# Optimization experiments

Measured on AMD Instinct MI355X. Metric: run time of the kernel, lower is better.

The kernel has to match this reference:

```python
import jax, jax.numpy as jnp
from jax import lax

D_MODEL = 2048
BATCH = 4
SEQ = 2048
DEPTH = 1
DEC_BATCH = 128
DEC_SEQ = 8

MIX_WIDTH = D_MODEL
C_CONV = MIX_WIDTH // 2
CONV_WIDTH = 31
RWKV_HEAD_DIM = 64
RWKV_WIDTH = MIX_WIDTH - C_CONV
RWKV_HEADS = RWKV_WIDTH // RWKV_HEAD_DIM
DECAY_LORA = 96
A_LORA = 96
GATE_LORA = 256
N_RWKV_COLS = 3 * RWKV_WIDTH + DECAY_LORA + A_LORA + GATE_LORA
N_IN_COLS = 2 * C_CONV + N_RWKV_COLS
N_MEM = 256
XA_HEADS = 4
XA_HEAD_DIM = D_MODEL // XA_HEADS
D_FF = 11 * D_MODEL // 4
FFN_CONV_WIDTH = 3
RMS_EPS = 1e-6
LN_EPS = 1e-5
GN_EPS = 64e-5


def rms_norm(x, g):
    xf = x.astype(jnp.float32)
    y = xf * lax.rsqrt(jnp.mean(xf * xf, axis=-1, keepdims=True) + RMS_EPS)
    return (y * g.astype(jnp.float32)).astype(x.dtype)


def layer_norm(x, g, b):
    xf = x.astype(jnp.float32)
    mu = jnp.mean(xf, axis=-1, keepdims=True)
    var = jnp.mean(jnp.square(xf - mu), axis=-1, keepdims=True)
    y = (xf - mu) * lax.rsqrt(var + LN_EPS) * g.astype(jnp.float32) + b.astype(jnp.float32)
    return y.astype(x.dtype)


def causal_dwconv(u, past, w, bias):
    k = w.shape[0]
    t = u.shape[1]
    full = jnp.concatenate([past.astype(u.dtype), u], axis=1)
    wf = w.astype(jnp.float32)
    acc = bias.astype(jnp.float32)
    for j in range(k):
        acc = acc + full[:, j:j + t].astype(jnp.float32) * wf[j]
    return acc.astype(u.dtype), full[:, t:]


def wkv_step(S, inp):
    r, w, k, v, a, b = inp
    sa = jnp.einsum('bhij,bhj->bhi', S, a)
    S = S * w[:, :, None, :] + sa[..., None] * b[:, :, None, :] + v[..., None] * k[:, :, None, :]
    y = jnp.einsum('bhij,bhj->bhi', S, r)
    return S, y


def rwkv7_mix(xs, wkv, p):
    f32 = jnp.float32
    b_, t_ = xs.shape[:2]
    W = RWKV_WIDTH
    heads = lambda z: z.reshape(b_, t_, RWKV_HEADS, RWKV_HEAD_DIM)
    r = xs[..., :W].astype(f32)
    k = xs[..., W:2 * W].astype(f32)
    v = xs[..., 2 * W:3 * W].astype(f32)
    o = 3 * W
    wd = xs[..., o:o + DECAY_LORA]
    ad = xs[..., o + DECAY_LORA:o + DECAY_LORA + A_LORA]
    gd = xs[..., o + DECAY_LORA + A_LORA:]
    w_log = -jax.nn.softplus(-(p['w0'] + jnp.tanh(wd) @ p['w_lora']).astype(f32)) - 0.5
    decay = jnp.exp(-jnp.exp(w_log))
    a = jax.nn.sigmoid((p['a0'] + ad @ p['a_lora']).astype(f32))
    g = (jax.nn.sigmoid(gd) @ p['g_lora']).astype(f32)
    kk = heads(k * p['k_k'].astype(f32))
    kk = kk / jnp.maximum(jnp.sqrt(jnp.sum(kk * kk, axis=-1, keepdims=True)), 1e-12)
    k = k * (1.0 + (a - 1.0) * p['k_a'].astype(f32))
    rh, kh, vh, ah = heads(r), heads(k), heads(v), heads(a)
    seq = tuple(jnp.moveaxis(z, 1, 0) for z in (rh, heads(decay), kh, vh, -kk, kk * ah))
    S_new, ys = lax.scan(wkv_step, wkv.astype(f32), seq)
    y = jnp.moveaxis(ys, 0, 1)
    mu = jnp.mean(y, axis=-1, keepdims=True)
    var = jnp.mean(jnp.square(y - mu), axis=-1, keepdims=True)
    yn = ((y - mu) * lax.rsqrt(var + GN_EPS)).reshape(b_, t_, W)
    yn = yn * p['ln_x_g'].astype(f32) + p['ln_x_b'].astype(f32)
    bonus = jnp.sum(rh * kh * heads(jnp.broadcast_to(p['r_k'].astype(f32), r.shape)), axis=-1, keepdims=True) * vh
    out = (yn + bonus.reshape(b_, t_, W)) * g
    return out.astype(xs.dtype), S_new


def memory_kv(mem, p):
    b_ = mem.shape[0]
    m = rms_norm(mem, p['norm_mem'])
    k = (m @ p['w_k']).reshape(b_, N_MEM, XA_HEADS, XA_HEAD_DIM)
    v = (m @ p['w_v']).reshape(b_, N_MEM, XA_HEADS, XA_HEAD_DIM)
    return k, v


def trunk_layer(x, mem_k, mem_v, conv_buf, shift, wkv, ffn_buf, p):
    b_, t_ = x.shape[:2]
    h = rms_norm(x, p['norm_mix_pre'])
    proj = h @ p['w_in']
    glu = proj[..., :C_CONV] * jax.nn.sigmoid(proj[..., C_CONV:2 * C_CONV])
    cv, new_conv = causal_dwconv(glu, conv_buf, p['conv_dw'], p['conv_dw_b'])
    cv = jax.nn.silu(layer_norm(cv, p['conv_ln_g'], p['conv_ln_b']))
    pr = proj[..., 2 * C_CONV:]
    prev = jnp.concatenate([shift[:, None].astype(pr.dtype), pr[:, :-1]], axis=1)
    xs = pr + (prev - pr) * p['rwkv_mu']
    new_shift = pr[:, -1]
    rw, new_wkv = rwkv7_mix(xs, wkv, p)
    mix = jnp.concatenate([cv, rw.astype(cv.dtype)], axis=-1) @ p['w_out']
    x = x + rms_norm(mix, p['norm_mix_post'])
    h = rms_norm(x, p['norm_xa_pre'])
    q = (h @ p['w_q']).reshape(b_, t_, XA_HEADS, XA_HEAD_DIM)
    s = jnp.einsum('bthd,bmhd->bhtm', q, mem_k.astype(q.dtype)).astype(jnp.float32) * (XA_HEAD_DIM ** -0.5)
    attn = jax.nn.softmax(s, axis=-1).astype(x.dtype)
    o = jnp.einsum('bhtm,bmhd->bthd', attn, mem_v.astype(x.dtype)).reshape(b_, t_, XA_HEADS * XA_HEAD_DIM)
    x = x + rms_norm(o @ p['w_o'], p['norm_xa_post'])
    h = rms_norm(x, p['norm_ffn_pre'])
    up = h @ p['w_up']
    uc, new_ffn = causal_dwconv(up, ffn_buf, p['ffn_dw'], p['ffn_dw_b'])
    act = jax.nn.silu(uc[..., :D_FF]) * uc[..., D_FF:]
    x = x + rms_norm(act @ p['w_down'], p['norm_ffn_post'])
    return x, new_conv, new_shift, new_wkv, new_ffn


def setup_inputs(seed: int = 0) -> dict:
    key = jax.random.key(seed)
    ks = iter(jax.random.split(key, 64))
    nrm = lambda shape, s=1.0: jax.random.normal(next(ks), shape, jnp.float32) * s
    gain = lambda n: 1.0 + nrm((DEPTH, n), 0.05)
    L = DEPTH
    return {
        'x_prompt': nrm((BATCH, SEQ, D_MODEL)),
        'x_sample': nrm((DEC_BATCH, DEC_SEQ, D_MODEL)),
        'cache_mem_k': nrm((L, DEC_BATCH, N_MEM, XA_HEADS, XA_HEAD_DIM)),
        'cache_mem_v': nrm((L, DEC_BATCH, N_MEM, XA_HEADS, XA_HEAD_DIM)),
        'state_conv': nrm((L, DEC_BATCH, CONV_WIDTH - 1, C_CONV), 0.5),
        'state_shift': nrm((L, DEC_BATCH, N_RWKV_COLS)),
        'state_wkv': nrm((L, DEC_BATCH, RWKV_HEADS, RWKV_HEAD_DIM, RWKV_HEAD_DIM), 0.1),
        'state_ffn': nrm((L, DEC_BATCH, FFN_CONV_WIDTH - 1, 2 * D_FF)),
        'mem_prompt': nrm((BATCH, N_MEM, D_MODEL)),
        'norm_mix_pre': gain(D_MODEL),
        'w_in': nrm((L, D_MODEL, N_IN_COLS), D_MODEL ** -0.5),
        'conv_dw': nrm((L, CONV_WIDTH, C_CONV), CONV_WIDTH ** -0.5),
        'conv_dw_b': nrm((L, C_CONV), 0.02),
        'conv_ln_g': gain(C_CONV),
        'conv_ln_b': nrm((L, C_CONV), 0.02),
        'rwkv_mu': jax.random.uniform(next(ks), (L, N_RWKV_COLS), jnp.float32),
        'w0': jax.random.uniform(next(ks), (L, RWKV_WIDTH), jnp.float32, -6.0, 1.0),
        'w_lora': nrm((L, DECAY_LORA, RWKV_WIDTH), 0.1 * DECAY_LORA ** -0.5),
        'a0': nrm((L, RWKV_WIDTH), 0.1),
        'a_lora': nrm((L, A_LORA, RWKV_WIDTH), 0.1 * A_LORA ** -0.5),
        'g_lora': nrm((L, GATE_LORA, RWKV_WIDTH), GATE_LORA ** -0.5),
        'k_k': 0.85 + nrm((L, RWKV_WIDTH), 0.05),
        'k_a': 1.0 + nrm((L, RWKV_WIDTH), 0.05),
        'r_k': nrm((L, RWKV_WIDTH), 0.1),
        'ln_x_g': gain(RWKV_WIDTH),
        'ln_x_b': nrm((L, RWKV_WIDTH), 0.02),
        'w_out': nrm((L, MIX_WIDTH, D_MODEL), MIX_WIDTH ** -0.5),
        'norm_mix_post': gain(D_MODEL),
        'norm_xa_pre': gain(D_MODEL),
        'norm_mem': gain(D_MODEL),
        'w_q': nrm((L, D_MODEL, XA_HEADS * XA_HEAD_DIM), D_MODEL ** -0.5),
        'w_k': nrm((L, D_MODEL, XA_HEADS * XA_HEAD_DIM), D_MODEL ** -0.5),
        'w_v': nrm((L, D_MODEL, XA_HEADS * XA_HEAD_DIM), D_MODEL ** -0.5),
        'w_o': nrm((L, XA_HEADS * XA_HEAD_DIM, D_MODEL), (XA_HEADS * XA_HEAD_DIM) ** -0.5),
        'norm_xa_post': gain(D_MODEL),
        'norm_ffn_pre': gain(D_MODEL),
        'w_up': nrm((L, D_MODEL, 2 * D_FF), D_MODEL ** -0.5),
        'ffn_dw': nrm((L, FFN_CONV_WIDTH, 2 * D_FF), FFN_CONV_WIDTH ** -0.5),
        'ffn_dw_b': nrm((L, 2 * D_FF), 0.02),
        'w_down': nrm((L, D_FF, D_MODEL), D_FF ** -0.5),
        'norm_ffn_post': gain(D_MODEL),
    }


def reference(x_prompt, x_sample, cache_mem_k, cache_mem_v, state_conv, state_shift, state_wkv, state_ffn,
              mem_prompt, norm_mix_pre, w_in, conv_dw, conv_dw_b, conv_ln_g, conv_ln_b, rwkv_mu, w0, w_lora,
              a0, a_lora, g_lora, k_k, k_a, r_k, ln_x_g, ln_x_b, w_out, norm_mix_post, norm_xa_pre, norm_mem,
              w_q, w_k, w_v, w_o, norm_xa_post, norm_ffn_pre, w_up, ffn_dw, ffn_dw_b, w_down, norm_ffn_post):
    bp = x_prompt.shape[0]
    dt = x_prompt.dtype
    yp, ys = x_prompt, x_sample
    conv_p, conv_s, shift_p, shift_s, wkv_p, wkv_s, ffn_p, ffn_s, memk_p, memv_p = ([] for _ in range(10))
    for l in range(DEPTH):
        p = {'norm_mix_pre': norm_mix_pre[l], 'w_in': w_in[l], 'conv_dw': conv_dw[l], 'conv_dw_b': conv_dw_b[l],
             'conv_ln_g': conv_ln_g[l], 'conv_ln_b': conv_ln_b[l], 'rwkv_mu': rwkv_mu[l], 'w0': w0[l],
             'w_lora': w_lora[l], 'a0': a0[l], 'a_lora': a_lora[l], 'g_lora': g_lora[l], 'k_k': k_k[l],
             'k_a': k_a[l], 'r_k': r_k[l], 'ln_x_g': ln_x_g[l], 'ln_x_b': ln_x_b[l], 'w_out': w_out[l],
             'norm_mix_post': norm_mix_post[l], 'norm_xa_pre': norm_xa_pre[l], 'norm_mem': norm_mem[l],
             'w_q': w_q[l], 'w_k': w_k[l], 'w_v': w_v[l], 'w_o': w_o[l], 'norm_xa_post': norm_xa_post[l],
             'norm_ffn_pre': norm_ffn_pre[l], 'w_up': w_up[l], 'ffn_dw': ffn_dw[l], 'ffn_dw_b': ffn_dw_b[l],
             'w_down': w_down[l], 'norm_ffn_post': norm_ffn_post[l]}
        mk, mv = memory_kv(mem_prompt, p)
        yp, c1, s1, w1, f1 = trunk_layer(
            yp, mk, mv,
            jnp.zeros((bp, CONV_WIDTH - 1, C_CONV), dt),
            jnp.zeros((bp, N_RWKV_COLS), dt),
            jnp.zeros((bp, RWKV_HEADS, RWKV_HEAD_DIM, RWKV_HEAD_DIM), jnp.float32),
            jnp.zeros((bp, FFN_CONV_WIDTH - 1, 2 * D_FF), dt), p)
        ys, c2, s2, w2, f2 = trunk_layer(ys, cache_mem_k[l], cache_mem_v[l], state_conv[l], state_shift[l],
                                         state_wkv[l], state_ffn[l], p)
        conv_p.append(c1); conv_s.append(c2); shift_p.append(s1); shift_s.append(s2)
        wkv_p.append(w1); wkv_s.append(w2); ffn_p.append(f1); ffn_s.append(f2)
        memk_p.append(mk); memv_p.append(mv)
    return (yp, ys, jnp.stack(conv_p), jnp.stack(conv_s), jnp.stack(shift_p), jnp.stack(shift_s),
            jnp.stack(wkv_p), jnp.stack(wkv_s), jnp.stack(ffn_p), jnp.stack(ffn_s),
            jnp.stack(memk_p), jnp.stack(memv_p))
```

## Files before the change

### kernel.hip

```cpp
#include <hip/hip_runtime.h>
#include <hip/hip_cooperative_groups.h>
#include <cstdio>
#include <cstdint>
namespace cg = cooperative_groups;
constexpr int D = 2048, MP = 8192, MS = 1024, M = MP + MS, SEQ = 2048, TS = 8, NBP = 4, NBS = 128;
constexpr int CC = 1024, CW = 31, RW = 1024, RH = 16, HD = 64;
constexpr int NRC = 3520, NRCP = 3584, NINP = 5632;
constexpr int NMEM = 256, XH = 4, XD = 512, DFF = 5632, DFF2 = 11264;
namespace pg8 {
#define PG8_LAS __attribute__((address_space(3)))
typedef unsigned short bf16_t;
typedef short bf16x8 __attribute__((ext_vector_type(8)));
typedef float f32x4 __attribute__((ext_vector_type(4)));
typedef unsigned u32x4 __attribute__((ext_vector_type(4)));
constexpr int BM = 256, BK = 64, HALF = 128, HTB = HALF * BK * 2  , STAGE_BYTES = 8 * HTB, NXCD = 8, WGM = 8;

__host__ __device__ __forceinline__ int lds_byte(int r, int c) { const int st = (r >> 4) * 2 + (c >> 5), rr = r & 15, cc = c & 31, ob = rr * 64 + cc * 2; return st * 1024 + (ob ^ (((ob >> 9) & 1) << 5)); }
__host__ __device__ __forceinline__ void stage_rc(int b, int& R, int& C) { const int st = b / 1024, sb = b % 1024, swz = sb ^ (((sb >> 9) & 1) << 5); R = (st >> 1) * 16 + swz / 64; C = (st & 1) * 32 + (swz % 64) / 2; }
__host__ __device__ __forceinline__ int perm32(int rho) { const int n = rho >> 4, i = rho & 15; return 8 * (i >> 2) + 4 * n + (i & 3); }

struct Unit { int pm, pn; };
struct Gemm { const bf16_t* A; const bf16_t* Bt; int M, N, K; };

struct StaticOrder {
// ... 455 lines not shown
    { const f32x4* s = (const f32x4*)inp(P, I_SCONV); f32x4* d = (f32x4*)(P.out + O_CS);
      for (int i = gt; i < NBS * 22 * 256; i += ngt) { const int b = i / (22 * 256), r = i - b * (22 * 256); d[(size_t)b * 30 * 256 + r] = s[(size_t)b * 30 * 256 + 8 * 256 + r]; } }
}

template <int R>
__device__ __forceinline__ void conv_task(const Params& P, const Ctx& C, LAS unsigned char* lds, int grow0  , int t0  , int sb  ) {
    unsigned char* ws = wsbase(P);
    const bf16* glu = (const bf16*)(ws + WS_GLU);
    LAS unsigned* st = (LAS unsigned*)lds;
    LAS float* red = (LAS float*)(lds + 98304);
    constexpr int NR = R + 30;
    const float* sconv = inp(P, I_SCONV); const float* cdw = inp(P, I_CDW);
    for (int p = C.tid; p < NR * 128; p += NT) {
        const int rr = p >> 7, ch = p & 127; const int t = t0 - 30 + rr;
        v4u v = (v4u){0u, 0u, 0u, 0u};
        if (t >= 0) v = *(const v4u*)(glu + (size_t)(grow0 - 30 + rr) * CC + ch * 8);
        else if (sb >= 0) { const float* s = sconv + ((size_t)sb * 30 + rr) * CC + ch * 8;
            const f32x4 a = *(const f32x4*)s, b = *(const f32x4*)(s + 4); v.x = pk2(a[0], a[1]); v.y = pk2(a[2], a[3]); v.z = pk2(b[0], b[1]); v.w = pk2(b[2], b[3]); }
        *(LAS v4u*)(st + rr * 512 + ch * 4) = v;
    }
    const int c = 2 * C.tid;
    f32x2 w[31];
#pragma unroll
    for (int j = 0; j < 31; ++j) w[j] = *(const f32x2*)(cdw + j * CC + c);
    const f32x2 bias = *(const f32x2*)(inp(P, I_CDWB) + c);
    f32x2 acc[R];
#pragma unroll
    for (int r = 0; r < R; ++r) acc[r] = bias;
    __syncthreads();
#pragma unroll
    for (int rr = 0; rr < NR; ++rr) {
        if ((rr & 3) == 0) asm volatile("" ::: "memory");
        const unsigned u = st[rr * 512 + C.tid]; const float x0 = bflo(u), x1 = bfhi(u);
#pragma unroll
        for (int r = 0; r < R; ++r) { const int j = rr - r; if (j >= 0 && j < 31) { acc[r][0] += x0 * w[j][0]; acc[r][1] += x1 * w[j][1]; } }
    }
    float s[R];
#pragma unroll
    for (int r = 0; r < R; ++r) s[r] = wave_sum(acc[r][0] + acc[r][1]);
    if (C.lane == 0) {
#pragma unroll
        for (int r = 0; r < R; ++r) red[C.wave * 16 + r] = s[r]; }
    __syncthreads();
    float mean[R];
#pragma unroll
    for (int r = 0; r < R; ++r) { float t = 0.f;
#pragma unroll
        for (int wv = 0; wv < 8; ++wv) t += red[wv * 16 + r];
        mean[r] = t * (1.0f / 1024.0f); }
    __syncthreads();
#pragma unroll
    for (int r = 0; r < R; ++r) { const float d0 = acc[r][0] - mean[r], d1 = acc[r][1] - mean[r]; acc[r][0] = d0; acc[r][1] = d1; s[r] = wave_sum(d0 * d0 + d1 * d1); }
    if (C.lane == 0) {
#pragma unroll
        for (int r = 0; r < R; ++r) red[C.wave * 16 + r] = s[r]; }
    __syncthreads();
    const f32x2 lg = *(const f32x2*)(inp(P, I_CLNG) + c), lb = *(const f32x2*)(inp(P, I_CLNB) + c);
    bf16* a2 = (bf16*)(ws + WS_A2);
#pragma unroll
    for (int r = 0; r < R; ++r) { float t = 0.f;
#pragma unroll
        for (int wv = 0; wv < 8; ++wv) t += red[wv * 16 + r];
        const float rstd = rsqrtf(t * (1.0f / 1024.0f) + 1e-5f);
        float y0 = acc[r][0] * rstd * lg[0] + lb[0], y1 = acc[r][1] * rstd * lg[1] + lb[1];
        y0 = y0 * sigm(y0); y1 = y1 * sigm(y1);
        *(unsigned*)(a2 + (size_t)(grow0 + r) * D + c) = pk2(y0, y1); }
    __syncthreads();
}

#define XS8(cp_, pp_, mp_, off_, xs_) do { const v4u cu_ = *(const v4u*)((cp_) + (off_)); const v4u pu_ = *(const v4u*)((pp_) + (off_)); \
        const f32x4 m0_ = *(const f32x4*)((mp_) + (off_)), m1_ = *(const f32x4*)((mp_) + (off_) + 4); float c_, p_; \
        c_ = bflo(cu_.x); p_ = bflo(pu_.x); xs_[0] = c_ + (p_ - c_) * m0_[0]; c_ = bfhi(cu_.x); p_ = bfhi(pu_.x); xs_[1] = c_ + (p_ - c_) * m0_[1]; \
        c_ = bflo(cu_.y); p_ = bflo(pu_.y); xs_[2] = c_ + (p_ - c_) * m0_[2]; c_ = bfhi(cu_.y); p_ = bfhi(pu_.y); xs_[3] = c_ + (p_ - c_) * m0_[3]; \
        c_ = bflo(cu_.z); p_ = bflo(pu_.z); xs_[4] = c_ + (p_ - c_) * m1_[0]; c_ = bfhi(cu_.z); p_ = bfhi(pu_.z); xs_[5] = c_ + (p_ - c_) * m1_[1]; \
        c_ = bflo(cu_.w); p_ = bflo(pu_.w); xs_[6] = c_ + (p_ - c_) * m1_[2]; c_ = bfhi(cu_.w); p_ = bfhi(pu_.w); xs_[7] = c_ + (p_ - c_) * m1_[3]; } while (0)
#define XS4(cp_, pp_, mp_, off_, xs_) do { const v2u cu_ = *(const v2u*)((cp_) + (off_)); const v2u pu_ = *(const v2u*)((pp_) + (off_)); const f32x4 m0_ = *(const f32x4*)((mp_) + (off_)); float c_, p_; \
        c_ = bflo(cu_.x); p_ = bflo(pu_.x); xs_[0] = c_ + (p_ - c_) * m0_[0]; c_ = bfhi(cu_.x); p_ = bfhi(pu_.x); xs_[1] = c_ + (p_ - c_) * m0_[1]; \
        c_ = bflo(cu_.y); p_ = bflo(pu_.y); xs_[2] = c_ + (p_ - c_) * m0_[2]; c_ = bfhi(cu_.y); p_ = bfhi(pu_.y); xs_[3] = c_ + (p_ - c_) * m0_[3]; } while (0)
__device__ __forceinline__ bf16x8 pack8(const float (&x)[8]) {
    v4u o; o.x = pk2(x[0], x[1]); o.y = pk2(x[2], x[3]); o.z = pk2(x[4], x[5]); o.w = pk2(x[6], x[7]);
    return __builtin_bit_cast(bf16x8, o);
}
__device__ __forceinline__ float tanh_fast(float x) { return 1.0f - 2.0f / (1.0f + __expf(2.0f * x)); }
template <int NH>
__device__ __forceinline__ void prep_wave(const Params& P, int rowbase, int hbase, int lane) {
    const int fr = lane & 15, fq = lane >> 4, row = rowbase + fr;
    unsigned char* ws = wsbase(P);
    const bf16* curp = (const bf16*)(ws + WS_PR) + (size_t)row * NRCP;
    const bf16* prvp = curp - NRCP;
    if (row < MP) { if ((row & (SEQ - 1)) == 0) prvp = (const bf16*)(ws + WS_SHB) + (size_t)NBS * NRCP; }
    else { const int rs = row - MP; if ((rs & 7) == 0) prvp = (const bf16*)(ws + WS_SHB) + (size_t)(rs >> 3) * NRCP; }
    const float* mup = inp(P, I_MU); const float* pkk = inp(P, I_KK); const float* pa0 = inp(P, I_A0); const float* pw0 = inp(P, I_W0); const float* pka = inp(P, I_KA); const float* prk = inp(P, I_RK);
    bf16x8 Aw[3], Aa[3], Ag[8];
    {   const bf16* c8 = curp + 3072 + 8 * fq; const bf16* p8 = prvp + 3072 + 8 * fq; const float* m8 = mup + 3072 + 8 * fq;
#pragma unroll
        for (int s = 0; s < 3; ++s) { float xs[8]; XS8(c8, p8, m8, 32 * s, xs);
#pragma unroll
            for (int e = 0; e < 8; ++e) xs[e] = tanh_fast(xs[e]);
            Aw[s] = pack8(xs); }
#pragma unroll
        for (int s = 0; s < 3; ++s) { float xs[8]; XS8(c8, p8, m8, 96 + 32 * s, xs); Aa[s] = pack8(xs); }
        asm volatile("" ::: "memory");
#pragma unroll
        for (int s = 0; s < 8; ++s) { if (s == 4) asm volatile("" ::: "memory");
            float xs[8]; XS8(c8, p8, m8, 192 + 32 * s, xs);
#pragma unroll
            for (int e = 0; e < 8; ++e) xs[e] = sigm(xs[e]);
            Ag[s] = pack8(xs); }
        asm volatile("" ::: "memory");
    }
    constexpr size_t SS = SB_STRIDE / 2;
    const f32x4 z4 = (f32x4){0.f, 0.f, 0.f, 0.f};
    const int c00 = hbase * 64 + 4 * fq;
    const bf16* c4 = curp + c00; const bf16* p4 = prvp + c00; const float* m4 = mup + c00;
    const float* qkk = pkk + c00; const float* qa0 = pa0 + c00; const float* qw0 = pw0 + c00; const float* qka = pka + c00; const float* qrk = prk + c00;
    const bf16* lw = (const bf16*)(ws + WS_LW) + (size_t)(hbase * 64 + fr) * 96 + 8 * fq; const bf16* la = (const bf16*)(ws + WS_LA) + (size_t)(hbase * 64 + fr) * 96 + 8 * fq;
    const bf16* lg = (const bf16*)(ws + WS_LG) + (size_t)(hbase * 64 + fr) * 256 + 8 * fq;
    bf16* sb = (bf16*)(ws + WS_SI) + (size_t)row * RW + c00; float* sw = (float*)(ws + WS_SW) + (size_t)row * RW + c00; bf16* gb = (bf16*)(ws + WS_G) + (size_t)row * RW + c00;
    float* bonp = (float*)(ws + WS_BON) + (size_t)row * RH + hbase;
#pragma unroll 1
    for (int hh = 0; hh < NH; ++hh) {
        float ss = 0.f;
#pragma unroll
        for (int nt = 0; nt < 4; ++nt) {
            float xk0[4]; XS4(c4, p4, m4, 1024 + 16 * nt, xk0);
            const f32x4 kkw = *(const f32x4*)(qkk + 16 * nt);
#pragma unroll
            for (int e = 0; e < 4; ++e) { const float t = xk0[e] * kkw[e]; ss += t * t; }
        }
        ss += __shfl_xor(ss, 16); ss += __shfl_xor(ss, 32);
        const float inv = 1.0f / fmaxf(sqrtf(ss), 1e-12f);
        float bon = 0.f;
#pragma unroll
        for (int nt = 0; nt < 4; ++nt) {
            asm volatile("" ::: "memory");
            f32x4 accW = z4, accA = z4, accG = z4;
            {   const bf16* lwn = lw + nt * (16 * 96); const bf16* lan = la + nt * (16 * 96); bf16x8 bw[3], ba[3];
#pragma unroll
                for (int s = 0; s < 3; ++s) { bw[s] = *(const bf16x8*)(lwn + 32 * s); ba[s] = *(const bf16x8*)(lan + 32 * s); }
#pragma unroll
                for (int s = 0; s < 3; ++s) { accW = __builtin_amdgcn_mfma_f32_16x16x32_bf16(bw[s], Aw[s], accW, 0, 0, 0); accA = __builtin_amdgcn_mfma_f32_16x16x32_bf16(ba[s], Aa[s], accA, 0, 0, 0); } }
            {   const bf16* lgn = lg + nt * (16 * 256); bf16x8 bg[8];
#pragma unroll
                for (int s = 0; s < 8; ++s) bg[s] = *(const bf16x8*)(lgn + 32 * s);
#pragma unroll
                for (int s = 0; s < 8; ++s) accG = __builtin_amdgcn_mfma_f32_16x16x32_bf16(bg[s], Ag[s], accG, 0, 0, 0); }
            float xr[4], xv[4], xkk[4];
            XS4(c4, p4, m4, 16 * nt, xr); XS4(c4, p4, m4, 1024 + 16 * nt, xkk); XS4(c4 + 2048, p4 + 2048, m4 + 2048, 16 * nt, xv);
            const f32x4 w0 = *(const f32x4*)(qw0 + 16 * nt), ka = *(const f32x4*)(qka + 16 * nt), rk = *(const f32x4*)(qrk + 16 * nt);
            const f32x4 kkw = *(const f32x4*)(qkk + 16 * nt), a0 = *(const f32x4*)(qa0 + 16 * nt);
            f32x4 vw; float vk[4], va[4], vb[4];
#pragma unroll
            for (int e = 0; e < 4; ++e) {
                const float ee = 0.6065306597126334f * sigm(w0[e] + accW[e]);
                vw[e] = __expf(-ee);
                const float a = sigm(a0[e] + accA[e]);
                const float kn = xkk[e] * kkw[e] * inv;
                const float k2 = xkk[e] * (1.0f + (a - 1.0f) * ka[e]);
                vk[e] = k2; va[e] = -kn; vb[e] = kn * a;
                bon += xr[e] * k2 * rk[e];
            }
            bf16* so = sb + 16 * nt;
            *(v2u*)(so + 0 * SS) = (v2u){pk2(xr[0], xr[1]), pk2(xr[2], xr[3])};
            *(v2u*)(so + 1 * SS) = (v2u){pk2(vk[0], vk[1]), pk2(vk[2], vk[3])};
            *(v2u*)(so + 2 * SS) = (v2u){pk2(xv[0], xv[1]), pk2(xv[2], xv[3])};
            *(v2u*)(so + 3 * SS) = (v2u){pk2(va[0], va[1]), pk2(va[2], va[3])};
            *(v2u*)(so + 4 * SS) = (v2u){pk2(vb[0], vb[1]), pk2(vb[2], vb[3])};
            *(f32x4*)(sw + 16 * nt) = vw;
            *(v2u*)(gb + 16 * nt) = (v2u){pk2(accG[0], accG[1]), pk2(accG[2], accG[3])};
        }
        bon += __shfl_xor(bon, 16); bon += __shfl_xor(bon, 32);
        if (fq == 0) bonp[hh] = bon;
        c4 += 64; p4 += 64; m4 += 64; qkk += 64; qa0 += 64; qw0 += 64; qka += 64; qrk += 64; lw += 64 * 96; la += 64 * 96; lg += 64 * 256; sb += 64; sw += 64; gb += 64;
    }
}

constexpr int TC = 32, STEPF = 5 * 64 + 16, STEPQ = STEPF / 4, CHUNKQ = TC * STEPQ;
template <int CTRL> __device__ __forceinline__ float dppf(float x) { return __builtin_bit_cast(float, __builtin_amdgcn_update_dpp(0, __builtin_bit_cast(int, x), CTRL, 0xF, 0xF, true)); }
__device__ __forceinline__ float allred16(float x) {
    x += dppf<0xB1>(x);
    x += dppf<0x4E>(x);
    x += dppf<0x141>(x);
    x += dppf<0x140>(x);
    return x;
}
#define SCAN_BAR() do { asm volatile("s_waitcnt lgkmcnt(0)" ::: "memory"); __builtin_amdgcn_s_barrier(); asm volatile("" ::: "memory"); } while (0)
#define SCAN_STEP(S01, S23, r4, w4, k4, a4, b4, v, yout) do { \
        f32x2 p2 = S01 * (f32x2){a4[0], a4[1]}; p2 = S23 * (f32x2){a4[2], a4[3]} + p2; \
        const float sa = allred16(p2[0] + p2[1]); const f32x2 sa2 = (f32x2){sa, sa}, v2 = (f32x2){v, v}; \
        f32x2 t01 = v2 * (f32x2){k4[0], k4[1]}, t23 = v2 * (f32x2){k4[2], k4[3]}; \
        t01 = sa2 * (f32x2){b4[0], b4[1]} + t01; t23 = sa2 * (f32x2){b4[2], b4[3]} + t23; \
        S01 = S01 * (f32x2){w4[0], w4[1]} + t01; S23 = S23 * (f32x2){w4[2], w4[3]} + t23; \
        f32x2 q2 = S01 * (f32x2){r4[0], r4[1]}; q2 = S23 * (f32x2){r4[2], r4[3]} + q2; \
        yout = allred16(q2[0] + q2[1]); } while (0)
__device__ __forceinline__ void scan_prompt(const Params& P, const Ctx& C, LAS unsigned char* lds, int chain, int rb) {
    unsigned char* ws = wsbase(P);
    const int b = chain >> 4, h = chain & 15, m0 = b * SEQ;
    LAS float* buf = (LAS float*)lds;
    constexpr int NCH = SEQ / TC;
    if (C.wave >= 4) {
        const int ht = C.tid - 256;
        const bf16* SB = (const bf16*)(ws + WS_SI); constexpr size_t SBS = SB_STRIDE / 2; const float* SW = (const float*)(ws + WS_SW);
        v4u stg[7];
#define SCAN_HLOAD(ck_) do { int htl = ht; asm volatile("" : "+v"(htl)); _Pragma("unroll") for (int q = 0; q < 7; ++q) { const int ip = htl + q * 256; if (ip < TC * 50) { const int t = ip / 50, p = ip - t * 50; \
            const size_t rowo = (size_t)(m0 + (ck_) * TC + t) * RW + h * 64; const void* src; \
            if (p < 32) { const int g = p >> 3; const int arr = g == 0 ? 0 : g == 1 ? 1 : g == 2 ? 3 : 4; src = SB + arr * SBS + rowo + 8 * (p & 7); } \
            else if (p < 34) src = SB + 2 * SBS + rowo + rb * 16 + 8 * (p - 32); \
            else src = SW + rowo + 4 * (p - 34); \
            stg[q] = *(const v4u*)src; } } } while (0)
#define SCAN_HWRITE(ck_) do { int htl = ht; asm volatile("" : "+v"(htl)); LAS float* dbase = buf + ((ck_) & 1) * (TC * STEPF); _Pragma("unroll") for (int q = 0; q < 7; ++q) { const int ip = htl + q * 256; if (ip < TC * 50) { const int t = ip / 50, p = ip - t * 50; \
            LAS float* d = dbase + t * STEPF; \
            if (p >= 34) *(LAS v4u*)(d + 64 + 4 * (p - 34)) = stg[q]; \
            else { const int g = p >> 3; const int off = p < 32 ? (g == 0 ? 0 : g == 1 ? 128 : g == 2 ? 192 : 256) + 8 * (p & 7) : 320 + 8 * (p - 32); \
                const v4u u = stg[q]; \
                *(LAS v4u*)(d + off) = (v4u){u.x << 16, u.x & 0xffff0000u, u.y << 16, u.y & 0xffff0000u}; \
                *(LAS v4u*)(d + off + 4) = (v4u){u.z << 16, u.z & 0xffff0000u, u.w << 16, u.w & 0xffff0000u}; } } } } while (0)
        SCAN_HLOAD(0); SCAN_HWRITE(0); SCAN_HLOAD(1);
        SCAN_BAR();
        for (int ck = 0; ck < NCH; ++ck) {
            if (ck + 1 < NCH) SCAN_HWRITE(ck + 1);
            if (ck + 2 < NCH) SCAN_HLOAD(ck + 2);
            SCAN_BAR();
        }
#undef SCAN_HLOAD
#undef SCAN_HWRITE
    } else {
        float* Y = (float*)(ws + WS_Y);
        const int rowl = C.lane >> 4, cl = C.lane & 15, irow = rb * 16 + C.wave * 4 + rowl;
        f32x2 S01 = (f32x2){0.f, 0.f}, S23 = (f32x2){0.f, 0.f};
        float yk = 0.f;
        SCAN_BAR();
        for (int ck = 0; ck < NCH; ++ck) {
            const LAS float* cb = buf + (ck & 1) * (TC * STEPF);
            f32x4 r4 = *(const LAS f32x4*)(cb + 0 * 64 + 4 * cl), w4 = *(const LAS f32x4*)(cb + 1 * 64 + 4 * cl), k4 = *(const LAS f32x4*)(cb + 2 * 64 + 4 * cl);
            f32x4 a4 = *(const LAS f32x4*)(cb + 3 * 64 + 4 * cl), b4 = *(const LAS f32x4*)(cb + 4 * 64 + 4 * cl); float v = cb[320 + C.wave * 4 + rowl];
#pragma unroll 4
            for (int t = 0; t < TC; ++t) {
                const LAS float* nb = cb + (t + 1 < TC ? t + 1 : t) * STEPF;
                const f32x4 nr = *(const LAS f32x4*)(nb + 0 * 64 + 4 * cl), nw = *(const LAS f32x4*)(nb + 1 * 64 + 4 * cl), nk = *(const LAS f32x4*)(nb + 2 * 64 + 4 * cl);
                const f32x4 na = *(const LAS f32x4*)(nb + 3 * 64 + 4 * cl), nbb = *(const LAS f32x4*)(nb + 4 * 64 + 4 * cl); const float nv = nb[320 + C.wave * 4 + rowl];
                float y; SCAN_STEP(S01, S23, r4, w4, k4, a4, b4, v, y);
                yk = (cl == (t & 15)) ? y : yk;
                if ((t & 15) == 15) Y[(size_t)(m0 + ck * TC + (t & ~15) + cl) * RW + h * 64 + irow] = yk;
                r4 = nr; w4 = nw; k4 = nk; a4 = na; b4 = nbb; v = nv;
            }
            SCAN_BAR();
        }
        float* so = P.out + O_WP + ((size_t)chain * 64 + irow) * 64 + 4 * cl;
        *(f32x4*)so = (f32x4){S01[0], S01[1], S23[0], S23[1]};
    }
    __syncthreads();
}
__device__ __forceinline__ f32x4 ld_bf4(const bf16* p) { const v2u u = *(const v2u*)p; return (f32x4){bflo(u.x), bfhi(u.x), bflo(u.y), bfhi(u.y)}; }
__device__ __forceinline__ void scan_sample(const Params& P, const Ctx& C, const float* swkv, int chain, int half) {
    unsigned char* ws = wsbase(P);
    const int b = chain >> 4, h = chain & 15, m0 = MP + 8 * b;
    const bf16* ub = (const bf16*)(ws + WS_SI) + (size_t)m0 * RW + h * 64; constexpr size_t SBS = SB_STRIDE / 2;
// ... 208 lines not shown
        int row0, nrow, sb = -1, t0;
        if (run < 256) { row0 = run * 32; nrow = 32; t0 = row0 & (SEQ - 1); } else { sb = run - 256; row0 = MP + 8 * sb; nrow = 8; t0 = 0; }
        float w[2][3][8], bs[2][8];
#pragma unroll
        for (int hf = 0; hf < 2; ++hf) {
#pragma unroll
            for (int j = 0; j < 3; ++j) { const f32x4 a = *(const f32x4*)(FW + j * DFF2 + hf * DFF + c), b2 = *(const f32x4*)(FW + j * DFF2 + hf * DFF + c + 4);
                w[hf][j][0] = a[0]; w[hf][j][1] = a[1]; w[hf][j][2] = a[2]; w[hf][j][3] = a[3]; w[hf][j][4] = b2[0]; w[hf][j][5] = b2[1]; w[hf][j][6] = b2[2]; w[hf][j][7] = b2[3]; }
            const f32x4 a = *(const f32x4*)(FB + hf * DFF + c), b2 = *(const f32x4*)(FB + hf * DFF + c + 4);
            bs[hf][0] = a[0]; bs[hf][1] = a[1]; bs[hf][2] = a[2]; bs[hf][3] = a[3]; bs[hf][4] = b2[0]; bs[hf][5] = b2[1]; bs[hf][6] = b2[2]; bs[hf][7] = b2[3];
        }
        float xm2[2][8], xm1[2][8];
#pragma unroll
        for (int hf = 0; hf < 2; ++hf) {
            if (sb >= 0) { const float* s = SF + (size_t)sb * 2 * DFF2 + hf * DFF + c;
                const f32x4 a = *(const f32x4*)s, b2 = *(const f32x4*)(s + 4), a1 = *(const f32x4*)(s + DFF2), b1 = *(const f32x4*)(s + DFF2 + 4);
                xm2[hf][0] = a[0]; xm2[hf][1] = a[1]; xm2[hf][2] = a[2]; xm2[hf][3] = a[3]; xm2[hf][4] = b2[0]; xm2[hf][5] = b2[1]; xm2[hf][6] = b2[2]; xm2[hf][7] = b2[3];
                xm1[hf][0] = a1[0]; xm1[hf][1] = a1[1]; xm1[hf][2] = a1[2]; xm1[hf][3] = a1[3]; xm1[hf][4] = b1[0]; xm1[hf][5] = b1[1]; xm1[hf][6] = b1[2]; xm1[hf][7] = b1[3]; }
            else if (t0 > 0) { unpack8(*(const v4u*)(UP + (size_t)(row0 - 2) * DFF2 + hf * DFF + c), xm2[hf]); unpack8(*(const v4u*)(UP + (size_t)(row0 - 1) * DFF2 + hf * DFF + c), xm1[hf]); }
            else {
#pragma unroll
                for (int e = 0; e < 8; ++e) { xm2[hf][e] = 0.f; xm1[hf][e] = 0.f; } }
        }
        for (int r0 = 0; r0 < nrow; r0 += 4) {
            v4u u[4][2];
#pragma unroll
            for (int i = 0; i < 4; ++i) { u[i][0] = *(const v4u*)(UP + (size_t)(row0 + r0 + i) * DFF2 + c); u[i][1] = *(const v4u*)(UP + (size_t)(row0 + r0 + i) * DFF2 + DFF + c); }
#pragma unroll
            for (int i = 0; i < 4; ++i) {
                float x[2][8], uc[2][8];
                unpack8(u[i][0], x[0]); unpack8(u[i][1], x[1]);
#pragma unroll
                for (int hf = 0; hf < 2; ++hf)
#pragma unroll
                    for (int e = 0; e < 8; ++e) { uc[hf][e] = bs[hf][e] + w[hf][0][e] * xm2[hf][e] + w[hf][1][e] * xm1[hf][e] + w[hf][2][e] * x[hf][e]; xm2[hf][e] = xm1[hf][e]; xm1[hf][e] = x[hf][e]; }
                float a[8];
#pragma unroll
                for (int e = 0; e < 8; ++e) a[e] = uc[0][e] * sigm(uc[0][e]) * uc[1][e];
                v4u o; o.x = pk2(a[0], a[1]); o.y = pk2(a[2], a[3]); o.z = pk2(a[4], a[5]); o.w = pk2(a[6], a[7]);
                *(v4u*)(ACT + (size_t)(row0 + r0 + i) * DFF + c) = o;
            }
        }
    }
}

template <bool COOP>
__global__ void __launch_bounds__(NT, 2) mega(Params P) {
    extern __shared__ __attribute__((aligned(16))) unsigned char lds_raw[];
    LAS unsigned char* lds = (LAS unsigned char*)lds_raw;
    Ctx C0; C0.tid = threadIdx.x; C0.lane = C0.tid & 63; C0.wave = __builtin_amdgcn_readfirstlane(C0.tid >> 6); C0.bid = blockIdx.x; C0.G = gridDim.x;
    C0.gw = C0.bid * 8 + C0.wave; C0.NGW = C0.G * 8;
    const int lo = P.ph_lo, hi = P.ph_hi;
    if (threadIdx.x < 4) ((LAS unsigned*)(lds + MISC_OFF))[threadIdx.x] = 0u;
    __syncthreads();
    XcdBarrier xbar; xbar.bar = nullptr; xbar.x = 0; xbar.st = nullptr;
    if constexpr (COOP) xbar = xcd_barrier_post((unsigned*)P.ws, (volatile LAS unsigned*)(lds + MISC_OFF));
#ifndef MK_ONLY
#define MK_ONLY -1
#endif
#define IN(k) ((MK_ONLY < 0 || MK_ONLY == (k)) && lo <= (k) && (k) < hi)
#define PH_CTX() Ctx C = C0; unsigned char* ws = wsbase(P); (void)ws; asm volatile("" : "+v"(C.tid), "+v"(C.lane), "+s"(C.wave), "+s"(C.gw), "+s"(C.bid))
#ifndef MK_REPMASK
#define MK_REPMASK 0
#endif
#define NREP(k) (((MK_REPMASK >> (k)) & 1) ? 2 : 1)
#define SEAM(k) do { if constexpr (COOP) { if (IN(k) && IN((k) + 1)) { if ((k) == 0) cg::this_grid().sync(); else xcd_barrier(xbar); } } } while (0)

    for (int rep_ = 0; rep_ < NREP(0); ++rep_) if (IN(0)) { PH_CTX(); p0_prologue(P, C, lds); __syncthreads(); }
    SEAM(0);
    for (int rep_ = 0; rep_ < NREP(1); ++rep_) if (IN(1)) { PH_CTX();
        { pg8::Gemm g{(const pg8::bf16_t*)(ws + WS_HB), (const pg8::bf16_t*)(ws + WS_WIN), M, NINP, D}; pg8::StaticOrder S; S.init(M, NINP, C.G, C.bid);
          pg8::EpiIn E{(pg8::bf16_t*)(ws + WS_GLU), (pg8::bf16_t*)(ws + WS_PR), P.out + O_CP, P.out + O_CS, P.out + O_SP, P.out + O_SS};
          pg8::gemm_phase<pg8::EpiIn, pg8::StaticOrder, PG8_ALIGN, PG8_SP2>(lds, g, S, E); }
        { pg8::Gemm g{(const pg8::bf16_t*)(ws + WS_MB), (const pg8::bf16_t*)(ws + WS_WKV), 1024, 4096, D}; pg8::StaticOrder S; S.init(1024, 4096, C.G, (C.bid + C.G - 24) % C.G);
          pg8::EpiKV E{P.out + O_MK, P.out + O_MV, (pg8::bf16_t*)(ws + WS_KB), (pg8::bf16_t*)(ws + WS_VT)};
          pg8::gemm_phase<pg8::EpiKV, pg8::StaticOrder, PG8_ALIGN, PG8_SP2>(lds, g, S, E); }
    }
    SEAM(1);
    for (int rep_ = 0; rep_ < NREP(2); ++rep_) if (IN(2)) { PH_CTX();
        SUBREP(0) for (int tk = C.bid; tk < 640; tk += C.G) {
            if (tk < 512) { const int b = tk >> 7, r0 = (tk & 127) * 16; conv_task<16>(P, C, lds, b * SEQ + r0, r0, -1); }
            else { const int sb = tk - 512; conv_task<8>(P, C, lds, MP + 8 * sb, 0, sb); }
        }
        SUBREP(1) for (int wt = C.gw; wt < 1152; wt += C.NGW) prep_wave<8>(P, (wt >> 1) * 16, (wt & 1) * 8, C.lane);
    }
    SEAM(2);
    for (int rep_ = 0; rep_ < NREP(3); ++rep_) if (IN(3)) { PH_CTX();
        const float* swkv = inp(P, I_SWKV);
        SUBREP(2) for (int tk = C.bid; tk < 256; tk += C.G) scan_prompt(P, C, lds, tk >> 2, tk & 3);
        SUBREP(3) for (int tk = C.bid; tk < 4096; tk += C.G) scan_sample(P, C, swkv, tk >> 1, tk & 1);
    }
    SEAM(3);
    for (int rep_ = 0; rep_ < NREP(4); ++rep_) if (IN(4)) { PH_CTX(); for (int m = C.gw; m < M; m += C.NGW) post_row(P, m, C.lane); }
    SEAM(4);
    for (int rep_ = 0; rep_ < NREP(5); ++rep_) if (IN(5)) { PH_CTX(); pg8::Gemm g{(const pg8::bf16_t*)(ws + WS_A2), (const pg8::bf16_t*)(ws + WS_WOUT), M, D, D}; pg8::StaticOrder S; S.init(M, D, C.G, C.bid);
        pg8::EpiF32 E{(float*)(ws + WS_MIX), D}; pg8::gemm_phase<pg8::EpiF32, pg8::StaticOrder, PG8_ALIGN, PG8_SP2>(lds, g, S, E); }
    SEAM(5);
    for (int rep_ = 0; rep_ < NREP(6); ++rep_) if (IN(6)) { PH_CTX(); const float* xp = inp(P, I_XP); const float* xs = inp(P, I_XS); const float* g1 = inp(P, I_NMIXPOST); const float* g2 = inp(P, I_NXAPRE);
        for (int m = C.gw; m < M; m += C.NGW) { const float* xr = m < MP ? xp + (size_t)m * D : xs + (size_t)(m - MP) * D;
        rowpass(xr, (const float*)(ws + WS_MIX) + (size_t)m * D, g1, (float*)(ws + WS_X1) + (size_t)m * D, g2, (bf16*)(ws + WS_HB) + (size_t)m * D, C.lane); } }
    SEAM(6);
    for (int rep_ = 0; rep_ < NREP(7); ++rep_) if (IN(7)) { PH_CTX(); pg8::Gemm g{(const pg8::bf16_t*)(ws + WS_HB), (const pg8::bf16_t*)(ws + WS_WQ), M, D, D}; pg8::StaticOrder S; S.init(M, D, C.G, C.bid);
        pg8::EpiBf16S E{(pg8::bf16_t*)(ws + WS_Q), D, 0.06375871479f  , nullptr};
        pg8::gemm_phase<pg8::EpiBf16S, pg8::StaticOrder, PG8_ALIGN, PG8_SP2>(lds, g, S, E); }
    SEAM(7);
    for (int rep_ = 0; rep_ < NREP(8); ++rep_) if (IN(8)) { PH_CTX();
        SUBREP(4) for (int tk = C.bid; tk < 256; tk += C.G) attn_prompt_task(P, C, lds, tk >> 6, (tk >> 4) & 3, tk & 15);
        SUBREP(5) for (int tk = C.bid; tk < 512; tk += C.G) attn_sample_task(P, C, lds, tk >> 2, tk & 3);
    }
    SEAM(8);
    for (int rep_ = 0; rep_ < NREP(9); ++rep_) if (IN(9)) { PH_CTX(); pg8::Gemm g{(const pg8::bf16_t*)(ws + WS_O), (const pg8::bf16_t*)(ws + WS_WO), M, D, D}; pg8::StaticOrder S; S.init(M, D, C.G, C.bid);
        pg8::EpiF32 E{(float*)(ws + WS_MIX), D}; pg8::gemm_phase<pg8::EpiF32, pg8::StaticOrder, PG8_ALIGN, PG8_SP2>(lds, g, S, E); }
    SEAM(9);
    for (int rep_ = 0; rep_ < NREP(10); ++rep_) if (IN(10)) { PH_CTX(); const float* g1 = inp(P, I_NXAPOST); const float* g2 = inp(P, I_NFFNPRE);
        for (int m = C.gw; m < M; m += C.NGW) { float* x1 = (float*)(ws + WS_X1) + (size_t)m * D;
        rowpass(x1, (const float*)(ws + WS_MIX) + (size_t)m * D, g1, x1, g2, (bf16*)(ws + WS_HB) + (size_t)m * D, C.lane); } }
    SEAM(10);
    for (int rep_ = 0; rep_ < NREP(11); ++rep_) if (IN(11)) { PH_CTX(); pg8::Gemm g{(const pg8::bf16_t*)(ws + WS_HB), (const pg8::bf16_t*)(ws + WS_WUP), M, DFF2, D}; pg8::StaticOrder S; S.init(M, DFF2, C.G, C.bid);
        pg8::EpiBf16S E{(pg8::bf16_t*)(ws + WS_UP), DFF2, 1.0f, P.out + O_FP};
        pg8::gemm_phase<pg8::EpiBf16S, pg8::StaticOrder, PG8_ALIGN, PG8_SP2>(lds, g, S, E); }
    SEAM(11);
    for (int rep_ = 0; rep_ < NREP(12); ++rep_) if (IN(12)) { PH_CTX(); ffn_conv_act(P, C); }
    SEAM(12);
    for (int rep_ = 0; rep_ < NREP(13); ++rep_) if (IN(13)) { PH_CTX(); pg8::Gemm g{(const pg8::bf16_t*)(ws + WS_ACT), (const pg8::bf16_t*)(ws + WS_WDN), M, D, DFF}; pg8::StaticOrder S; S.init(M, D, C.G, C.bid);
        pg8::EpiF32 E{(float*)(ws + WS_MIX), D}; pg8::gemm_phase<pg8::EpiF32, pg8::StaticOrder, PG8_ALIGN, PG8_SP2>(lds, g, S, E); }
    SEAM(13);
    for (int rep_ = 0; rep_ < NREP(14); ++rep_) if (IN(14)) { PH_CTX(); const float* g1 = inp(P, I_NFFNPOST);
        for (int m = C.gw; m < M; m += C.NGW) { const float* x2 = (const float*)(ws + WS_X1) + (size_t)m * D;
        float* yo = m < MP ? P.out + O_YP + (size_t)m * D : P.out + O_YS + (size_t)(m - MP) * D;
        rowpass(x2, (const float*)(ws + WS_MIX) + (size_t)m * D, g1, yo, nullptr, nullptr, C.lane); } }
#undef IN
#undef SEAM
}

#ifndef MK_ONE_LAUNCH
#define MK_ONE_LAUNCH 1
#endif
extern "C" void kernel_launch(void* const* d_in, const int* in_sizes, int n_in, void* d_out, int out_size, void* d_ws, size_t ws_size, hipStream_t stream) {
    static int grid = 0;
    if (grid == 0) {
        if (n_in != N_IN || (size_t)out_size != O_END || ws_size < WS_END) { fprintf(stderr, "kernel_launch: unexpected sizes: n_in %d out %d ws %zu (need %zu)\n", n_in, out_size, ws_size, (size_t)WS_END); grid = -1; return; }
        int dev = 0, cus = 0, per_cu = 0;
        (void)hipGetDevice(&dev); (void)hipDeviceGetAttribute(&cus, hipDeviceAttributeMultiprocessorCount, dev);
        (void)hipFuncSetAttribute((const void*)mega<(MK_ONE_LAUNCH != 0)>, hipFuncAttributeMaxDynamicSharedMemorySize, LDS_BYTES);
        (void)hipOccupancyMaxActiveBlocksPerMultiprocessor(&per_cu, (const void*)mega<(MK_ONE_LAUNCH != 0)>, NT, LDS_BYTES);
        fprintf(stderr, "kernel_launch: cus %d, occupancy query %d block(s)/CU, ws %zu MiB\n", cus, per_cu, ws_size >> 20);
        (void)hipGetLastError();
        grid = cus;
        if (per_cu < 1) { fprintf(stderr, "kernel_launch: occupancy query says 0 blocks per CU\n"); }
    }
    if (grid < 0) return;
    if (hipMemsetAsync(d_ws, 0, 16384, stream) != hipSuccess) { fprintf(stderr, "kernel_launch: hipMemsetAsync failed\n"); return; }
    Params p{};
    for (int i = 0; i < N_IN; ++i) p.in[i] = (const float*)d_in[i];
    p.out = (float*)d_out; p.ws = (unsigned char*)d_ws;
#if MK_ONE_LAUNCH
    p.ph_lo = 0; p.ph_hi = NPHASE;
    void* args[] = {&p};
    hipError_t e = hipLaunchCooperativeKernel((const void*)mega<true>, dim3(grid), dim3(NT), args, LDS_BYTES, stream);
    if (e != hipSuccess) fprintf(stderr, "cooperative launch failed: %s (grid %d)\n", hipGetErrorString(e), grid);
#else
    for (int ph = 0; ph < NPHASE; ++ph) { p.ph_lo = ph; p.ph_hi = ph + 1; hipLaunchKernelGGL((mega<false>), dim3(grid), dim3(NT), LDS_BYTES, stream, p); }
#endif
}
```

Baseline: 2.268 ms.

## Stage RWKV LoRA weights in LDS per block with double-buffered async loads

The RWKV prep step changes from independent per-wave work to per-block tasks of 128 rows, where the 8 waves share the per-head decay, a and gate LoRA weight tiles. These tiles are streamed into double-buffered LDS with global_load_lds, prefetching the next head while the current one is computed. Each wave previously read the same weights straight from global memory, so this cuts redundant weight traffic. In exchange it adds a block barrier and a vmcnt wait per head, and the task count drops to 144, which may leave many blocks idle.

New measurement: 2.206 ms. -2.7%, faster.

```diff
diff --git a/kernel.hip b/kernel.hip
--- a/kernel.hip
+++ b/kernel.hip
@@ -561,15 +561,22 @@
     return __builtin_bit_cast(bf16x8, o);
 }
 __device__ __forceinline__ float tanh_fast(float x) { return 1.0f - 2.0f / (1.0f + __expf(2.0f * x)); }
+constexpr int PBUF = 57344;
 template <int NH>
-__device__ __forceinline__ void prep_wave(const Params& P, int rowbase, int hbase, int lane) {
-    const int fr = lane & 15, fq = lane >> 4, row = rowbase + fr;
+__device__ __forceinline__ void prep_task(const Params& P, const Ctx& C, LAS unsigned char* lds, int rowblock, int hbase) {
+    const int lane = C.lane, fr = lane & 15, fq = lane >> 4, row = rowblock * 128 + C.wave * 16 + fr;
     unsigned char* ws = wsbase(P);
     const bf16* curp = (const bf16*)(ws + WS_PR) + (size_t)row * NRCP;
     const bf16* prvp = curp - NRCP;
     if (row < MP) { if ((row & (SEQ - 1)) == 0) prvp = (const bf16*)(ws + WS_SHB) + (size_t)NBS * NRCP; }
     else { const int rs = row - MP; if ((rs & 7) == 0) prvp = (const bf16*)(ws + WS_SHB) + (size_t)(rs >> 3) * NRCP; }
     const float* mup = inp(P, I_MU); const float* pkk = inp(P, I_KK); const float* pa0 = inp(P, I_A0); const float* pw0 = inp(P, I_W0); const float* pka = inp(P, I_KA); const float* prk = inp(P, I_RK);
+    const bf16* gw = (const bf16*)(ws + WS_LW); const bf16* ga = (const bf16*)(ws + WS_LA); const bf16* gg = (const bf16*)(ws + WS_LG);
+#define PREP_STAGE(h_, b_) do { int ll = lane; asm volatile("" : "+v"(ll)); _Pragma("unroll") for (int q = 0; q < 7; ++q) { const int i = C.wave + 8 * q; const int pi = 64 * i + ll; const bf16* src; \
+        if (i < 12) src = gw + (size_t)(h_) * 6144 + pi * 8; else if (i < 24) src = ga + (size_t)(h_) * 6144 + (pi - 768) * 8; \
+        else { const int p2_ = pi - 1536, r = p2_ >> 5, c = (p2_ & 31) ^ (r & 15); src = gg + (size_t)(h_) * 16384 + r * 256 + c * 8; } \
+        __builtin_amdgcn_global_load_lds((const unsigned*)src, (LAS unsigned*)(lds + (b_) * PBUF + i * 1024), 16, 0, 0); } } while (0)
+    PREP_STAGE(hbase, 0);
     bf16x8 Aw[3], Aa[3], Ag[8];
     {   const bf16* c8 = curp + 3072 + 8 * fq; const bf16* p8 = prvp + 3072 + 8 * fq; const float* m8 = mup + 3072 + 8 * fq;
 #pragma unroll
@@ -588,17 +595,20 @@
             Ag[s] = pack8(xs); }
         asm volatile("" ::: "memory");
     }
+    asm volatile("s_waitcnt vmcnt(0)" ::: "memory");
+    __syncthreads();
     constexpr size_t SS = SB_STRIDE / 2;
     const f32x4 z4 = (f32x4){0.f, 0.f, 0.f, 0.f};
     const int c00 = hbase * 64 + 4 * fq;
     const bf16* c4 = curp + c00; const bf16* p4 = prvp + c00; const float* m4 = mup + c00;
     const float* qkk = pkk + c00; const float* qa0 = pa0 + c00; const float* qw0 = pw0 + c00; const float* qka = pka + c00; const float* qrk = prk + c00;
-    const bf16* lw = (const bf16*)(ws + WS_LW) + (size_t)(hbase * 64 + fr) * 96 + 8 * fq; const bf16* la = (const bf16*)(ws + WS_LA) + (size_t)(hbase * 64 + fr) * 96 + 8 * fq;
-    const bf16* lg = (const bf16*)(ws + WS_LG) + (size_t)(hbase * 64 + fr) * 256 + 8 * fq;
     bf16* sb = (bf16*)(ws + WS_SI) + (size_t)row * RW + c00; float* sw = (float*)(ws + WS_SW) + (size_t)row * RW + c00; bf16* gb = (bf16*)(ws + WS_G) + (size_t)row * RW + c00;
     float* bonp = (float*)(ws + WS_BON) + (size_t)row * RH + hbase;
+    const int lwo = fr * 192 + fq * 16, lgo = 24576 + fr * 512;
 #pragma unroll 1
     for (int hh = 0; hh < NH; ++hh) {
+        if (hh + 1 < NH) PREP_STAGE(hbase + hh + 1, (hh + 1) & 1);
+        const LAS unsigned char* wb = lds + (hh & 1) * PBUF;
         float ss = 0.f;
 #pragma unroll
         for (int nt = 0; nt < 4; ++nt) {
@@ -614,16 +624,11 @@
         for (int nt = 0; nt < 4; ++nt) {
             asm volatile("" ::: "memory");
             f32x4 accW = z4, accA = z4, accG = z4;
-            {   const bf16* lwn = lw + nt * (16 * 96); const bf16* lan = la + nt * (16 * 96); bf16x8 bw[3], ba[3];
-#pragma unroll
-                for (int s = 0; s < 3; ++s) { bw[s] = *(const bf16x8*)(lwn + 32 * s); ba[s] = *(const bf16x8*)(lan + 32 * s); }
-#pragma unroll
-                for (int s = 0; s < 3; ++s) { accW = __builtin_amdgcn_mfma_f32_16x16x32_bf16(bw[s], Aw[s], accW, 0, 0, 0); accA = __builtin_amdgcn_mfma_f32_16x16x32_bf16(ba[s], Aa[s], accA, 0, 0, 0); } }
-            {   const bf16* lgn = lg + nt * (16 * 256); bf16x8 bg[8];
-#pragma unroll
-                for (int s = 0; s < 8; ++s) bg[s] = *(const bf16x8*)(lgn + 32 * s);
-#pragma unroll
-                for (int s = 0; s < 8; ++s) accG = __builtin_amdgcn_mfma_f32_16x16x32_bf16(bg[s], Ag[s], accG, 0, 0, 0); }
+#pragma unroll
+            for (int s = 0; s < 3; ++s) { const bf16x8 bw = *(const LAS bf16x8*)(wb + lwo + nt * 3072 + s * 64), ba = *(const LAS bf16x8*)(wb + 12288 + lwo + nt * 3072 + s * 64);
+                accW = __builtin_amdgcn_mfma_f32_16x16x32_bf16(bw, Aw[s], accW, 0, 0, 0); accA = __builtin_amdgcn_mfma_f32_16x16x32_bf16(ba, Aa[s], accA, 0, 0, 0); }
+#pragma unroll
+            for (int s = 0; s < 8; ++s) { const bf16x8 bg = *(const LAS bf16x8*)(wb + lgo + nt * 8192 + (((4 * s + fq) ^ fr) * 16)); accG = __builtin_amdgcn_mfma_f32_16x16x32_bf16(bg, Ag[s], accG, 0, 0, 0); }
             float xr[4], xv[4], xkk[4];
             XS4(c4, p4, m4, 16 * nt, xr); XS4(c4, p4, m4, 1024 + 16 * nt, xkk); XS4(c4 + 2048, p4 + 2048, m4 + 2048, 16 * nt, xv);
             const f32x4 w0 = *(const f32x4*)(qw0 + 16 * nt), ka = *(const f32x4*)(qka + 16 * nt), rk = *(const f32x4*)(qrk + 16 * nt);
@@ -650,8 +655,11 @@
         }
         bon += __shfl_xor(bon, 16); bon += __shfl_xor(bon, 32);
         if (fq == 0) bonp[hh] = bon;
-        c4 += 64; p4 += 64; m4 += 64; qkk += 64; qa0 += 64; qw0 += 64; qka += 64; qrk += 64; lw += 64 * 96; la += 64 * 96; lg += 64 * 256; sb += 64; sw += 64; gb += 64;
-    }
+        c4 += 64; p4 += 64; m4 += 64; qkk += 64; qa0 += 64; qw0 += 64; qka += 64; qrk += 64; sb += 64; sw += 64; gb += 64;
+        asm volatile("s_waitcnt vmcnt(0)" ::: "memory");
+        __syncthreads();
+    }
+#undef PREP_STAGE
 }
 
 constexpr int TC = 32, STEPF = 5 * 64 + 16, STEPQ = STEPF / 4, CHUNKQ = TC * STEPQ;
@@ -1026,7 +1034,7 @@
             if (tk < 512) { const int b = tk >> 7, r0 = (tk & 127) * 16; conv_task<16>(P, C, lds, b * SEQ + r0, r0, -1); }
             else { const int sb = tk - 512; conv_task<8>(P, C, lds, MP + 8 * sb, 0, sb); }
         }
-        SUBREP(1) for (int wt = C.gw; wt < 1152; wt += C.NGW) prep_wave<8>(P, (wt >> 1) * 16, (wt & 1) * 8, C.lane);
+        SUBREP(1) for (int tk = C.bid; tk < 144; tk += C.G) prep_task<8>(P, C, lds, tk >> 1, (tk & 1) * 8);
     }
     SEAM(2);
     for (int rep_ = 0; rep_ < NREP(3); ++rep_) if (IN(3)) { PH_CTX();
```
